# Kernel optimization log

Hardware: AMD Instinct MI355X
Metric: run time of the kernel (lower is better)

## Reference

```python
"""One layer of a hybrid bidirectional encoder trunk (parallel head groups, Hymba-style),
applied with the same weights to two request groups.

Inputs:  x_prompt (BATCH, SEQ, D_MODEL), x_sample (DEC_BATCH, DEC_SEQ, D_MODEL),
         mem_prompt (BATCH, MEM_TOKENS, D_MODEL), mem_sample (DEC_BATCH, MEM_TOKENS, D_MODEL),
         plus layer weights stacked over DEPTH.
Outputs: (y_prompt (BATCH, SEQ, D_MODEL), y_sample (DEC_BATCH, DEC_SEQ, D_MODEL)).

Per layer:
  h = x + W_out [ NA(q_a,k_a,v_a) || DiffAttn(rope(q_b), rope(k_b), v_b) ],  [q_a..v_b] = RMSNorm(x) W_in
  h = h + MemCrossAttn(RMSNorm(h), RMSNorm(mem))
  h = h + SwiGLU(RMSNorm(h))
followed by one final RMSNorm.
"""
import math
import jax, jax.numpy as jnp
from jax import lax
import numpy as np

D_MODEL = 2048
BATCH = 2
SEQ = 16384
DEPTH = 1
DEC_BATCH = 4
DEC_SEQ = 4096

GRID_W = 64
NA_HEADS = 8
NA_HD = 128
NA_WIN_ROWS = 8
NA_WIN_COLS = 16
DIFF_HEADS = 8
DIFF_DK = 64
DIFF_DV = 2 * DIFF_DK
Q_BLOCK = 128
ROPE_THETA = 10000.0
MEM_TOKENS = 256
MEM_HEADS = 4
MEM_HD = D_MODEL // MEM_HEADS
D_FF = ((8 * D_MODEL // 3 + 255) // 256) * 256
NA_W = NA_HEADS * NA_HD
DIFF_QK_W = DIFF_HEADS * 2 * DIFF_DK
DIFF_V_W = DIFF_HEADS * DIFF_DV
MIX_W = NA_W + DIFF_V_W
IN_W = 3 * NA_W + 2 * DIFF_QK_W + DIFF_V_W
RMS_EPS = 1e-6
SUBLN_EPS = 1e-5


def rms_norm(x, g, eps=RMS_EPS):
    xf = x.astype(jnp.float32)
    y = xf * lax.rsqrt(jnp.mean(xf * xf, axis=-1, keepdims=True) + eps)
    return (y * g.astype(jnp.float32)).astype(x.dtype)


def rotary_tables(T):
    inv = 1.0 / (ROPE_THETA ** (jnp.arange(0, DIFF_DK, 2, dtype=jnp.float32) / DIFF_DK))
    ang = jnp.arange(T, dtype=jnp.float32)[:, None] * inv[None, :]
    ang = jnp.concatenate([ang, ang], axis=-1)
    return jnp.cos(ang), jnp.sin(ang)


def apply_rope(x, cos, sin):
    c = cos[None, :, None, None, :]
    s = sin[None, :, None, None, :]
    xf = x.astype(jnp.float32)
    x1, x2 = jnp.split(xf, 2, axis=-1)
    rot = jnp.concatenate([-x2, x1], axis=-1)
    return (xf * c + rot * s).astype(x.dtype)


def neighbourhood_attention(q, k, v, rpb):
    """2-D neighbourhood attention. q,k,v: (B, T, NA_HEADS, NA_HD); rpb: (NA_HEADS, 2*NA_WIN_ROWS-1, 2*NA_WIN_COLS-1)."""
    B, T = q.shape[0], q.shape[1]
    rows = T // GRID_W
    wr = min(NA_WIN_ROWS, rows)
    q4 = q.reshape(B, rows, GRID_W, NA_HEADS, NA_HD)
    k4 = k.reshape(B, rows, GRID_W, NA_HEADS, NA_HD)
    v4 = v.reshape(B, rows, GRID_W, NA_HEADS, NA_HD)
    col_start = np.clip(np.arange(GRID_W) - NA_WIN_COLS // 2, 0, GRID_W - NA_WIN_COLS)
    col_idx = col_start[:, None] + np.arange(NA_WIN_COLS)[None, :]
    dc_idx = col_idx - np.arange(GRID_W)[:, None] + (NA_WIN_COLS - 1)
    scale = NA_HD ** -0.5

    def row_block(r):
        rs = jnp.clip(r - wr // 2, 0, rows - wr)
        q_r = lax.dynamic_index_in_dim(q4, r, axis=1, keepdims=False)
        k_rows = lax.dynamic_slice_in_dim(k4, rs, wr, axis=1)
        v_rows = lax.dynamic_slice_in_dim(v4, rs, wr, axis=1)
        k_win = k_rows[:, :, col_idx]
        v_win = v_rows[:, :, col_idx]
        dr_idx = rs + jnp.arange(wr) - r + (NA_WIN_ROWS - 1)
        bias = rpb[:, dr_idx[None, :, None], dc_idx[:, None, :]]
        s = jnp.einsum('bchd,bicjhd->bhcij', q_r, k_win).astype(jnp.float32) * scale
        s = s + bias.astype(jnp.float32)[None]
        p = jax.nn.softmax(s.reshape(B, NA_HEADS, GRID_W, wr * NA_WIN_COLS), axis=-1)
        p = p.reshape(B, NA_HEADS, GRID_W, wr, NA_WIN_COLS).astype(v.dtype)
        return jnp.einsum('bhcij,bicjhd->bchd', p, v_win)

    out = lax.map(row_block, jnp.arange(rows, dtype=jnp.int32))
    return out.transpose(1, 0, 2, 3, 4).reshape(B, T, NA_W)


def differential_attention(q, k, v, lam, g_subln, lam_init):
    """q,k: (B, T, H, 2, DIFF_DK) (already rotated); v: (B, T, H, DIFF_DV)."""
    B, T = q.shape[0], q.shape[1]
    nblk = T // Q_BLOCK
    scale = DIFF_DK ** -0.5
    qb = q.reshape(B, nblk, Q_BLOCK, DIFF_HEADS, 2, DIFF_DK).transpose(1, 0, 2, 3, 4, 5)

    def q_block(qi):
        s = jnp.einsum('bqhsd,bkhsd->bhsqk', qi, k).astype(jnp.float32) * scale
        p = jax.nn.softmax(s, axis=-1)
        a = (p[:, :, 0] - lam * p[:, :, 1]).astype(v.dtype)
        return jnp.einsum('bhqk,bkhd->bqhd', a, v)

    o = lax.map(q_block, qb).transpose(1, 0, 2, 3, 4).reshape(B, T, DIFF_HEADS, DIFF_DV)
    o = rms_norm(o, g_subln, eps=SUBLN_EPS) * (1.0 - lam_init)
    return o.reshape(B, T, DIFF_V_W)


def memory_cross_attention(h, mem, g_x, g_mem, w_mq, w_mkv, w_mo):
    B, T = h.shape[0], h.shape[1]
    M = mem.shape[1]
    hn = rms_norm(h, g_x)
    mn = rms_norm(mem, g_mem)
    q = (hn @ w_mq).reshape(B, T, MEM_HEADS, MEM_HD)
    kv = mn @ w_mkv
    k = kv[..., :D_MODEL].reshape(B, M, MEM_HEADS, MEM_HD)
    v = kv[..., D_MODEL:].reshape(B, M, MEM_HEADS, MEM_HD)
    s = jnp.einsum('bqhd,bkhd->bhqk', q, k).astype(jnp.float32) * (MEM_HD ** -0.5)
    p = jax.nn.softmax(s, axis=-1).astype(v.dtype)
    o = jnp.einsum('bhqk,bkhd->bqhd', p, v).reshape(B, T, D_MODEL)
    return o @ w_mo


def swiglu_ffn(h, g_ffn, w_gate_up, w_down):
    hn = rms_norm(h, g_ffn)
    gu = hn @ w_gate_up
    gate, up = gu[..., :D_FF], gu[..., D_FF:]
    return (jax.nn.silu(gate) * up) @ w_down


def encoder_trunk(x, mem, g_mix, w_in, rpb, lam_q1, lam_k1, lam_q2, lam_k2, g_subln, w_out,
                  g_xattn, g_mem, w_mq, w_mkv, w_mo, g_ffn, w_gate_up, w_down, g_final):
    B, T = x.shape[0], x.shape[1]
    cos, sin = rotary_tables(T)
    splits = [NA_W, 2 * NA_W, 3 * NA_W, 3 * NA_W + DIFF_QK_W, 3 * NA_W + 2 * DIFF_QK_W]
    for l in range(DEPTH):
        lam_init = 0.8 - 0.6 * math.exp(-0.3 * l)
        xn = rms_norm(x, g_mix[l])
        proj = xn @ w_in[l]
        na_q, na_k, na_v, df_q, df_k, df_v = jnp.split(proj, splits, axis=-1)
        na_o = neighbourhood_attention(
            na_q.reshape(B, T, NA_HEADS, NA_HD),
            na_k.reshape(B, T, NA_HEADS, NA_HD),
            na_v.reshape(B, T, NA_HEADS, NA_HD), rpb[l])
        df_q = apply_rope(df_q.reshape(B, T, DIFF_HEADS, 2, DIFF_DK), cos, sin)
        df_k = apply_rope(df_k.reshape(B, T, DIFF_HEADS, 2, DIFF_DK), cos, sin)
        lam = (jnp.exp(jnp.sum(lam_q1[l].astype(jnp.float32) * lam_k1[l].astype(jnp.float32)))
               - jnp.exp(jnp.sum(lam_q2[l].astype(jnp.float32) * lam_k2[l].astype(jnp.float32)))
               + lam_init)
        df_o = differential_attention(df_q, df_k, df_v.reshape(B, T, DIFF_HEADS, DIFF_DV),
                                      lam, g_subln[l], lam_init)
        x = x + jnp.concatenate([na_o, df_o], axis=-1) @ w_out[l]
        x = x + memory_cross_attention(x, mem, g_xattn[l], g_mem[l], w_mq[l], w_mkv[l], w_mo[l])
        x = x + swiglu_ffn(x, g_ffn[l], w_gate_up[l], w_down[l])
    return rms_norm(x, g_final)


def setup_inputs(seed: int = 0) -> dict:
    key = jax.random.key(seed)
    ks = jax.random.split(key, 24)
    f32 = jnp.float32

    def w(k, shape, fan_in):
        return jax.random.normal(k, shape, f32) * (fan_in ** -0.5)

    def gain(k, shape):
        return 1.0 + 0.01 * jax.random.normal(k, shape, f32)

    return {
        "x_prompt": jax.random.normal(ks[0], (BATCH, SEQ, D_MODEL), f32),
        "x_sample": jax.random.normal(ks[1], (DEC_BATCH, DEC_SEQ, D_MODEL), f32),
        "mem_prompt": jax.random.normal(ks[2], (BATCH, MEM_TOKENS, D_MODEL), f32),
        "mem_sample": jax.random.normal(ks[3], (DEC_BATCH, MEM_TOKENS, D_MODEL), f32),
        "g_mix": gain(ks[4], (DEPTH, D_MODEL)),
        "w_in": w(ks[5], (DEPTH, D_MODEL, IN_W), D_MODEL),
        "rpb": 0.1 * jax.random.normal(ks[6], (DEPTH, NA_HEADS, 2 * NA_WIN_ROWS - 1, 2 * NA_WIN_COLS - 1), f32),
        "lam_q1": 0.1 * jax.random.normal(ks[7], (DEPTH, DIFF_DK), f32),
        "lam_k1": 0.1 * jax.random.normal(ks[8], (DEPTH, DIFF_DK), f32),
        "lam_q2": 0.1 * jax.random.normal(ks[9], (DEPTH, DIFF_DK), f32),
        "lam_k2": 0.1 * jax.random.normal(ks[10], (DEPTH, DIFF_DK), f32),
        "g_subln": gain(ks[11], (DEPTH, DIFF_DV)),
        "w_out": w(ks[12], (DEPTH, MIX_W, D_MODEL), MIX_W),
        "g_xattn": gain(ks[13], (DEPTH, D_MODEL)),
        "g_mem": gain(ks[14], (DEPTH, D_MODEL)),
        "w_mq": w(ks[15], (DEPTH, D_MODEL, D_MODEL), D_MODEL),
        "w_mkv": w(ks[16], (DEPTH, D_MODEL, 2 * D_MODEL), D_MODEL),
        "w_mo": w(ks[17], (DEPTH, D_MODEL, D_MODEL), D_MODEL),
        "g_ffn": gain(ks[18], (DEPTH, D_MODEL)),
        "w_gate_up": w(ks[19], (DEPTH, D_MODEL, 2 * D_FF), D_MODEL),
        "w_down": w(ks[20], (DEPTH, D_FF, D_MODEL), D_FF),
        "g_final": gain(ks[21], (D_MODEL,)),
    }


def reference(x_prompt, x_sample, mem_prompt, mem_sample, g_mix, w_in, rpb, lam_q1, lam_k1,
              lam_q2, lam_k2, g_subln, w_out, g_xattn, g_mem, w_mq, w_mkv, w_mo, g_ffn,
              w_gate_up, w_down, g_final):
    y_prompt = encoder_trunk(x_prompt, mem_prompt, g_mix, w_in, rpb, lam_q1, lam_k1, lam_q2, lam_k2,
                             g_subln, w_out, g_xattn, g_mem, w_mq, w_mkv, w_mo, g_ffn,
                             w_gate_up, w_down, g_final)
    y_sample = encoder_trunk(x_sample, mem_sample, g_mix, w_in, rpb, lam_q1, lam_k1, lam_q2, lam_k2,
                             g_subln, w_out, g_xattn, g_mem, w_mq, w_mkv, w_mo, g_ffn,
                             w_gate_up, w_down, g_final)
    return (y_prompt, y_sample)
```

## Files before the change

### kernel.hip

```cpp
#include <hip/hip_runtime.h>
#include <hip/hip_cooperative_groups.h>
#include <cstdio>
#include <cstdint>
namespace cg = cooperative_groups;

#ifndef MK_MULTI
#define MK_MULTI 0
#endif

#define LAS __attribute__((address_space(3)))
typedef unsigned short bf16_t;
typedef short bf16x8 __attribute__((ext_vector_type(8)));
typedef short s16x4 __attribute__((ext_vector_type(4)));
typedef float f32x2 __attribute__((ext_vector_type(2)));
typedef float f32x4 __attribute__((ext_vector_type(4)));
typedef float f32x16 __attribute__((ext_vector_type(16)));
typedef unsigned u32x2 __attribute__((ext_vector_type(2)));
typedef unsigned u32x4 __attribute__((ext_vector_type(4)));

constexpr int DM = 2048, TP = 16384, TS = 4096, NP = 2 * TP, NS = 4 * TS, MT = NP + NS;
constexpr int INW = 6144, DFF = 5632, NGU = 2 * DFF, MEMT = 256, NMEM = 6 * MEMT, NSW = 1024;
constexpr float RMS_EPS = 1e-6f, SUBLN_EPS = 1e-5f, LOG2E = 1.4426950408889634f;
constexpr float NA_QS = 0.08838834764831845f * LOG2E, DF_QS = 0.125f * LOG2E, MEM_QS = 0.04419417382415922f * LOG2E;
constexpr float LAM_INIT = 0.2f;

constexpr size_t MiB = 1u << 20;
constexpr size_t WS_SS = 0, WS_RS0 = 6 * MiB, WS_ROPE = 7 * MiB, WS_WIN = 11 * MiB, WS_WOUT = 35 * MiB, WS_WMQ = 43 * MiB, WS_WMO = 51 * MiB,
                 WS_WMKV = 59 * MiB, WS_WGU = 75 * MiB, WS_WDN = 119 * MiB, WS_MN = 141 * MiB, WS_KB = 147 * MiB, WS_VB = 153 * MiB,
                 WS_WQK = 159 * MiB, WS_WVO = 183 * MiB, WS_O1 = 207 * MiB, WS_XB = 239 * MiB, WS_BIG = 431 * MiB, WS_END = 1007 * MiB;
constexpr size_t WS_BAR = 6 * MiB + 512 * 1024;
constexpr size_t WS_H1B = WS_BIG, WS_S = WS_BIG + 192 * MiB, WS_P = WS_BIG + 384 * MiB, WS_ACT = WS_BIG;

constexpr int LDS_BYTES = 147456, NTHREADS = 512;

__device__ __forceinline__ unsigned cvt_pk_bf16(float lo, float hi) { unsigned r; asm volatile("v_cvt_pk_bf16_f32 %0, %1, %2" : "=v"(r) : "v"(lo), "v"(hi)); return r; }
__device__ __forceinline__ unsigned f2bf(float f) { unsigned u = __builtin_bit_cast(unsigned, f); return (u + 0x7fffu + ((u >> 16) & 1u)) >> 16; }
__device__ __forceinline__ unsigned pk2(float lo, float hi) { return f2bf(lo) | (f2bf(hi) << 16); }
__device__ __forceinline__ float wave_sum(float v) {
#pragma unroll
    for (int o = 1; o < 64; o <<= 1) v += __shfl_xor(v, o);
    return v;
}
__device__ __forceinline__ float wave_max(float v) {
#pragma unroll
    for (int o = 1; o < 64; o <<= 1) v = fmaxf(v, __shfl_xor(v, o));
    return v;
}
__device__ __forceinline__ int tid_l(int widk) { int t; asm volatile("v_mbcnt_lo_u32_b32 %0, -1, 0\n\tv_mbcnt_hi_u32_b32 %0, -1, %0\n\tv_or_b32 %0, %1, %0" : "=&v"(t) : "s"(widk << 6)); return t; }
__device__ __forceinline__ void grid_barrier(unsigned* ctr, unsigned target, int tid) {
    asm volatile("s_waitcnt vmcnt(0) lgkmcnt(0)" ::: "memory");
    __syncthreads();
    if (tid == 0) {
        __builtin_amdgcn_fence(__ATOMIC_RELEASE, "agent");
        asm volatile("s_waitcnt vmcnt(0)" ::: "memory");
        (void)__hip_atomic_fetch_add(ctr, 1u, __ATOMIC_RELAXED, __HIP_MEMORY_SCOPE_AGENT);
        unsigned spins = 0;
        while (__hip_atomic_load(ctr, __ATOMIC_RELAXED, __HIP_MEMORY_SCOPE_AGENT) < target && ++spins < (1u << 22)) __builtin_amdgcn_s_sleep(2);
        __builtin_amdgcn_fence(__ATOMIC_ACQUIRE, "agent");
        asm volatile("s_waitcnt vmcnt(0)" ::: "memory");
    }
    __syncthreads();
}
__device__ __forceinline__ int batch_of_pm(int pm) { return pm < 128 ? (pm >> 6) : 2 + ((pm - 128) >> 4); }

namespace pg8 {
constexpr int BM = 256, BK = 64, HALF = 128, HTB = HALF * BK * 2, STAGE_BYTES = 8 * HTB, NXCD = 8, WGM = 4;
__host__ __device__ __forceinline__ int lds_byte(int r, int c) { const int st = (r >> 4) * 2 + (c >> 5), rr = r & 15, cc = c & 31, ob = rr * 64 + cc * 2; return st * 1024 + (ob ^ (((ob >> 9) & 1) << 5)); }
__host__ __device__ __forceinline__ void stage_rc(int b, int& R, int& C) { const int st = b / 1024, sb = b % 1024, swz = sb ^ (((sb >> 9) & 1) << 5); R = (st >> 1) * 16 + swz / 64; C = (st & 1) * 32 + (swz % 64) / 2; }
__host__ __device__ __forceinline__ int perm32(int rho) { const int n = rho >> 4, i = rho & 15; return 8 * (i >> 2) + 4 * n + (i & 3); }

struct Unit { int pm, pn, z; };

__device__ __forceinline__ void tile_decode(int wgid, int nM, int nN, int& pm, int& pn) {
    const int nwg = nM * nN;
    { const int q = nwg / NXCD, r = nwg % NXCD, xcd = wgid % NXCD, off = wgid / NXCD; wgid = (xcd < r ? xcd * (q + 1) : r * (q + 1) + (xcd - r) * q) + off; }
    const int nig = WGM * nN, gid = wgid / nig, fm = gid * WGM, gsz = (nM - fm) < WGM ? (nM - fm) : WGM;
    pm = fm + ((wgid % nig) % gsz); pn = (wgid % nig) / gsz;
}
struct Sched {
    const char *A0, *B0, *A1, *B1; int nM0, nN0, n0, nM1, n1; size_t tA, tB, bstride; int G, c;
    __device__ __forceinline__ bool next(int i, Unit& u) const {
        int L = i * G + c;
        if (L < n0) { tile_decode(L, nM0, nN0, u.pm, u.pn); u.z = 0; return true; }
        L -= n0; if (L < n1) { u.pm = L % nM1; u.pn = L / nM1; u.z = 1; return true; }
        return false;
    }
    __device__ __forceinline__ const char* abase(const Unit& u) const { return (u.z ? A1 : A0) + (size_t)u.pm * tA; }
    __device__ __forceinline__ const char* bbase(const Unit& u) const { return (u.z ? B1 : B0) + (size_t)u.pn * tB + (bstride ? (size_t)batch_of_pm(u.pm) * bstride : (size_t)0); }
};
struct PreSched {
    const char *Kb, *Vb, *Wmq, *Wmo; int G, c;
    __device__ __forceinline__ bool next(int i, Unit& u) const { const int L = i * G + c; if (L >= 384) return false; u.z = L / 8; const int t = L & 7; if (u.z < 24) { u.pm = 0; u.pn = t; } else { u.pm = t; u.pn = 0; } return true; }
    __device__ __forceinline__ const char* abase(const Unit& u) const { const int zz = u.z % 24, b = zz >> 2, h = zz & 3;
        return u.z < 24 ? Kb + ((size_t)(b * 256) * DM + h * 512) * 2 : Wmo + ((size_t)(u.pm * 256) * DM + h * 512) * 2; }
    __device__ __forceinline__ const char* bbase(const Unit& u) const { const int zz = u.z % 24, b = zz >> 2, h = zz & 3;
        return u.z < 24 ? Wmq + ((size_t)(u.pn * 256) * DM + h * 512) * 2 : Vb + ((size_t)(b * 256) * DM + h * 512) * 2; }
};

template <class Epi, class SchedT, bool ALIGN_EPI, bool SP2>
__device__ __forceinline__ void gemm_phase(LAS unsigned char* lds, const int widk, const int K, const int ld, const SchedT& S, const Epi& E) {
    const int tid = tid_l(widk), wid = __builtin_amdgcn_readfirstlane(tid >> 6), lane = tid & 63, wr = wid >> 2, wc = wid & 3, fr = lane & 15, fq = lane >> 4;
    const int nt = K / BK;
    unsigned voffA[2], voffB[2];
#pragma unroll
    for (int i = 0; i < 2; ++i) { int R, C; stage_rc(tid * 16 + i * 8192, R, C); const int Rb = Epi::PERM ? ((R & ~31) + perm32(R & 31)) : R;
        voffA[i] = (unsigned)(R * ld + C) * 2u; voffB[i] = (unsigned)(Rb * ld + C) * 2u; }
    const size_t kstep = (size_t)(BK * 2);
    const size_t hstep = (size_t)HALF * ld * 2;
    const unsigned ldsw = (unsigned)wid * 1024u;
    const int aoff = lds_byte(wr * 64 + fr, fq * 8), boff = lds_byte(wc * 32 + fr, fq * 8);
#define PG8_SA(b, h) (((b) * 2 + (h)) * HTB)
#define PG8_SB(b, h) ((4 + (b) * 2 + (h)) * HTB)
#define PG8_STAGE(bufoff, gbase, voff) do { _Pragma("unroll") for (int _i = 0; _i < 2; ++_i) \
        __builtin_amdgcn_global_load_lds((const unsigned*)((const char*)(gbase) + (voff)[_i]), (LAS unsigned*)(lds + (bufoff) + ldsw + _i * 8192), 16, 0, 0); } while (0)
#define PG8_LDA(dst, b, h) do { _Pragma("unroll") for (int m = 0; m < 4; ++m) _Pragma("unroll") for (int k = 0; k < 2; ++k) dst[m][k] = *(const LAS bf16x8*)(lds + PG8_SA(b, h) + aoff + m * 2048 + k * 1024); } while (0)
#define PG8_LDB(dst, b, h) do { _Pragma("unroll") for (int n = 0; n < 2; ++n) _Pragma("unroll") for (int k = 0; k < 2; ++k) dst[n][k] = *(const LAS bf16x8*)(lds + PG8_SB(b, h) + boff + n * 2048 + k * 1024); } while (0)
#define PG8_MMA(ai, bj, At, Bt) do { __builtin_amdgcn_s_setprio(1); _Pragma("unroll") for (int m = 0; m < 4; ++m) _Pragma("unroll") for (int n = 0; n < 2; ++n) _Pragma("unroll") for (int k = 0; k < 2; ++k) \
        acc[ai][bj][m][n] = __builtin_amdgcn_mfma_f32_16x16x32_bf16(Bt[n][k], At[m][k], acc[ai][bj][m][n], 0, 0, 0); __builtin_amdgcn_s_setprio(0); } while (0)
#define PG8_WAIT_V(n) asm volatile("s_waitcnt vmcnt(" #n ")" ::: "memory")
#define PG8_WAIT_L(n) asm volatile("s_waitcnt lgkmcnt(" #n ")" ::: "memory")
#define PG8_BAR __builtin_amdgcn_s_barrier()
#define PG8_SCHED __builtin_amdgcn_sched_barrier(0)
    Unit cur, nxt; int ui = 0;
    if (!S.next(0, cur)) return;
    f32x4 acc[2][2][4][2];
#pragma unroll
    for (int a = 0; a < 2; ++a)
#pragma unroll
        for (int b = 0; b < 2; ++b)
#pragma unroll
            for (int m = 0; m < 4; ++m)
#pragma unroll
                for (int n = 0; n < 2; ++n) acc[a][b][m][n] = (f32x4){0.f, 0.f, 0.f, 0.f};
    bf16x8 At[4][2], B0[2][2], B1[2][2];
    const char* cA = S.abase(cur); const char* cB = S.bbase(cur);
    if constexpr (SP2) {
        PG8_STAGE(PG8_SB(0, 0), cB, voffB); PG8_STAGE(PG8_SB(0, 1), cB + hstep, voffB); PG8_STAGE(PG8_SA(0, 0), cA, voffA); PG8_STAGE(PG8_SA(0, 1), cA + hstep, voffA);
        if (wr == 1) PG8_BAR;
        PG8_WAIT_V(2); PG8_BAR;
        PG8_STAGE(PG8_SB(1, 0), cB + kstep, voffB); PG8_STAGE(PG8_SA(1, 0), cA + kstep, voffA); PG8_STAGE(PG8_SB(1, 1), cB + hstep + kstep, voffB);
        PG8_WAIT_V(6); PG8_BAR;
    } else {
        PG8_STAGE(PG8_SB(0, 0), cB, voffB); PG8_STAGE(PG8_SA(0, 0), cA, voffA); PG8_STAGE(PG8_SB(0, 1), cB + hstep, voffB); PG8_STAGE(PG8_SA(0, 1), cA + hstep, voffA);
        if (wr == 1) PG8_BAR;
        PG8_WAIT_V(4); PG8_BAR;
        PG8_STAGE(PG8_SB(1, 0), cB + kstep, voffB); PG8_STAGE(PG8_SA(1, 0), cA + kstep, voffA); PG8_STAGE(PG8_SB(1, 1), cB + hstep + kstep, voffB);
        PG8_WAIT_V(6); PG8_BAR;
    }
    for (;;) {
        const bool has_next = S.next(ui + 1, nxt);
        const char* nA = has_next ? S.abase(nxt) : cA; const char* nB = has_next ? S.bbase(nxt) : cB;
        for (int t = 0; t < nt; t += 2) {
            const bool last = (t == nt - 2);
            const char* a1 = cA + (size_t)(t + 1) * kstep;
            const char* a2 = last ? nA : cA + (size_t)(t + 2) * kstep; const char* b2 = last ? nB : cB + (size_t)(t + 2) * kstep;
            const char* a3 = a2 + kstep; const char* b3 = b2 + kstep;
            if constexpr (SP2) {
            PG8_LDB(B0, 0, 0); PG8_LDB(B1, 0, 1); PG8_SCHED; PG8_LDA(At, 0, 0); PG8_STAGE(PG8_SA(1, 1), a1 + hstep, voffA);
            PG8_WAIT_V(8); PG8_WAIT_L(0); PG8_BAR; PG8_MMA(0, 0, At, B0); PG8_MMA(0, 1, At, B1); PG8_BAR; PG8_SCHED;
            PG8_LDA(At, 0, 1); PG8_STAGE(PG8_SB(0, 0), b2, voffB); PG8_STAGE(PG8_SB(0, 1), b2 + hstep, voffB); PG8_STAGE(PG8_SA(0, 0), a2, voffA);
            PG8_WAIT_V(8); PG8_WAIT_L(0); PG8_BAR; PG8_MMA(1, 0, At, B0); PG8_MMA(1, 1, At, B1); PG8_BAR; PG8_SCHED;
            PG8_LDB(B0, 1, 0); PG8_LDB(B1, 1, 1); PG8_SCHED; PG8_LDA(At, 1, 0); PG8_STAGE(PG8_SA(0, 1), a2 + hstep, voffA);
            PG8_WAIT_V(8); PG8_WAIT_L(0); PG8_BAR; PG8_MMA(0, 0, At, B0); PG8_MMA(0, 1, At, B1); PG8_BAR; PG8_SCHED;
            PG8_LDA(At, 1, 1); PG8_STAGE(PG8_SB(1, 0), b3, voffB); PG8_STAGE(PG8_SB(1, 1), b3 + hstep, voffB); PG8_STAGE(PG8_SA(1, 0), a3, voffA);
            PG8_WAIT_V(8); PG8_WAIT_L(0); PG8_BAR; PG8_MMA(1, 0, At, B0); PG8_MMA(1, 1, At, B1); PG8_BAR; PG8_SCHED;
            } else {
            PG8_LDB(B0, 0, 0); PG8_SCHED; PG8_LDA(At, 0, 0); PG8_STAGE(PG8_SA(1, 1), a1 + hstep, voffA);
            PG8_WAIT_L(8); PG8_BAR; PG8_WAIT_L(0); PG8_MMA(0, 0, At, B0); PG8_BAR; PG8_SCHED;
            PG8_LDB(B1, 0, 1); PG8_STAGE(PG8_SB(0, 0), b2, voffB);
            PG8_BAR; PG8_WAIT_L(0); PG8_MMA(0, 1, At, B1); PG8_BAR;
            PG8_LDA(At, 0, 1); PG8_STAGE(PG8_SA(0, 0), a2, voffA);
            PG8_BAR; PG8_WAIT_L(0); PG8_MMA(1, 0, At, B0); PG8_BAR; PG8_SCHED;
            PG8_STAGE(PG8_SB(0, 1), b2 + hstep, voffB);
            PG8_WAIT_V(6); PG8_BAR; PG8_MMA(1, 1, At, B1); PG8_BAR;
            PG8_LDB(B0, 1, 0); PG8_SCHED; PG8_LDA(At, 1, 0); PG8_STAGE(PG8_SA(0, 1), a2 + hstep, voffA);
            PG8_WAIT_L(8); PG8_BAR; PG8_WAIT_L(0); PG8_MMA(0, 0, At, B0); PG8_BAR; PG8_SCHED;
            PG8_LDB(B1, 1, 1); PG8_STAGE(PG8_SB(1, 0), b3, voffB);
            PG8_BAR; PG8_WAIT_L(0); PG8_MMA(0, 1, At, B1); PG8_BAR;
            PG8_LDA(At, 1, 1); PG8_STAGE(PG8_SA(1, 0), a3, voffA);
            PG8_BAR; PG8_WAIT_L(0); PG8_MMA(1, 0, At, B0); PG8_BAR; PG8_SCHED;
            PG8_STAGE(PG8_SB(1, 1), b3 + hstep, voffB);
            PG8_WAIT_V(6); PG8_BAR; PG8_MMA(1, 1, At, B1); PG8_BAR;
            }
        }
        if constexpr (ALIGN_EPI) { if (wr == 0) PG8_BAR; }
        E(acc, cur, wr, wc, fr, fq);
        if (!has_next) break;
#pragma unroll
        for (int a = 0; a < 2; ++a)
#pragma unroll
            for (int b = 0; b < 2; ++b)
#pragma unroll
                for (int m = 0; m < 4; ++m)
#pragma unroll
                    for (int n = 0; n < 2; ++n) acc[a][b][m][n] = (f32x4){0.f, 0.f, 0.f, 0.f};
        cur = nxt; cA = nA; cB = nB; ++ui;
        if constexpr (ALIGN_EPI) { if (wr == 1) PG8_BAR; }
    }
    PG8_WAIT_V(0);
    if constexpr (!ALIGN_EPI) { if (wr == 0) PG8_BAR; }
    PG8_BAR;
#undef PG8_SA
#undef PG8_SB
#undef PG8_STAGE
#undef PG8_LDA
#undef PG8_LDB
#undef PG8_MMA
#undef PG8_WAIT_V
#undef PG8_WAIT_L
#undef PG8_BAR
#undef PG8_SCHED
}
// ... 402 lines not shown
    bf16x8 qr[8];
#pragma unroll
    for (int d0 = 0; d0 < 8; ++d0) qr[d0] = *(const bf16x8*)(Qw + d0 * 16);
    float m_reg = -1e30f, l_reg = 0.f; f32x16 o[4];
#pragma unroll
    for (int d = 0; d < 4; ++d) o[d] = f32x16{};
#define NDMA(kr, b) do { const char* kt = (const char*)Kh + (size_t)(kr) * (64 * INW * 2); const char* vt = (const char*)Vh + (size_t)(kr) * (64 * INW * 2); \
        __builtin_amdgcn_global_load_lds((const unsigned*)(kt + kgo[0]), (LAS unsigned*)(ldsl + OFF_K + (b) * SHM_K + widu * 1024), 16, 0, 0); \
        __builtin_amdgcn_global_load_lds((const unsigned*)(kt + kgo[1]), (LAS unsigned*)(ldsl + OFF_K + (b) * SHM_K + widu * 1024 + 8192), 16, 0, 0); \
        __builtin_amdgcn_global_load_lds((const unsigned*)(vt + vgo[0]), (LAS unsigned*)(ldsl + (b) * SHM_V + widu * 1024), 16, 0, 0); \
        __builtin_amdgcn_global_load_lds((const unsigned*)(vt + vgo[1]), (LAS unsigned*)(ldsl + (b) * SHM_V + widu * 1024 + 8192), 16, 0, 0); } while (0)
    NDMA(klo, 0); asm volatile("s_waitcnt vmcnt(0)" ::: "memory"); __syncthreads();
#pragma unroll 1
    for (int kr = klo; kr < khi; ++kr) {
        const int b = (kr - klo) & 1;
        if (kr + 1 < khi) NDMA(kr + 1, b ^ 1);
        if (kr >= rsw && kr < rsw + 8) {
            f32x16 p0 = f32x16{}, p1 = f32x16{};
            const char* Ks = K_lds + b * SHM_K;
#pragma unroll
            for (int d0 = 0; d0 < 8; ++d0) { const int cb = (d0 * 16 + hi * 8) * 2;
                const bf16x8 b0 = *(const bf16x8*)(Ks + KSWZ128(r32, cb)); const bf16x8 b1 = *(const bf16x8*)(Ks + KSWZ128(32 + r32, cb));
                p0 = __builtin_amdgcn_mfma_f32_32x32x16_bf16(b0, qr[d0], p0, 0, 0, 0); p1 = __builtin_amdgcn_mfma_f32_32x32x16_bf16(b1, qr[d0], p1, 0, 0, 0); }
            const float* brow = rpbL + (kr - rq + 7) * 31;
#pragma unroll
            for (int r = 0; r < 16; ++r) {
                const int kc = crow(r, hi), kc2 = kc + 32;
                const int i0 = min(max(kc - c + 15, 0), 30), i1 = min(max(kc2 - c + 15, 0), 30);
                const float b0 = brow[i0], b1 = brow[i1];
                p0[r] = ((unsigned)(kc - cs) < 16u) ? p0[r] + b0 : -1e30f;
                p1[r] = ((unsigned)(kc2 - cs) < 16u) ? p1[r] + b1 : -1e30f;
            }
            float alpha; bf16x8 pa0, pa1, pa2, pa3;
            softmax_tile(p0, p1, m_reg, l_reg, alpha, pa0, pa1, pa2, pa3);
            ATT_RESC(alpha);
            pv_all(o, vb0 + b * SHM_V, pa0, pa1, pa2, pa3);
        }
        asm volatile("s_waitcnt vmcnt(0)" ::: "memory");
        __syncthreads();
    }
#undef NDMA
    if (hi == 0) li_l[r32] = l_reg;
    asm volatile("s_waitcnt lgkmcnt(0)" ::: "memory");
    bf16_t* stg = (bf16_t*)(lds + OFF_STG) + wid * 4096;
#pragma unroll
    for (int r = 0; r < 16; ++r) { const float rl = __builtin_amdgcn_rcpf(li_l[crow(r, hi)]);
#pragma unroll
        for (int d = 0; d < 4; ++d) stg[crow(r, hi) * 128 + d * 32 + r32] = (bf16_t)f2bf(o[d][r] * rl); }
    asm volatile("s_waitcnt lgkmcnt(0)" ::: "memory");
    bf16_t* gp = mix + (size_t)(rowbase + rq * 64 + 32 * (wid & 1) + (lane >> 4)) * DM + h * 128 + (lane & 15) * 8;
#pragma unroll
    for (int i = 0; i < 8; ++i) { const u32x4 v = *(const u32x4*)(stg + (i * 4 + (lane >> 4)) * 128 + (lane & 15) * 8); *(u32x4*)gp = v; gp += 4 * DM; }
    __syncthreads();
}
#undef SBAR
}

template <int MODE> __device__ __forceinline__ int dest_row(int n) {
    if (MODE == 1) { if (n < 3072 || n >= 5120) return n; const int d = n & 63, blk = n & ~63, nn = d >> 5, dd = d & 31; return blk + 32 * (dd >> 4) + 8 * ((dd >> 2) & 3) + 4 * nn + (dd & 3); }
    if (MODE == 2) { if (n < DFF) return 256 * (n >> 7) + (n & 127); const int n2 = n - DFF; return 256 * (n2 >> 7) + 128 + (n2 & 127); }
    return n;
}
template <int MODE> __device__ __forceinline__ void p0_transpose_item(const float* __restrict__ W, int K, int N, bf16_t* __restrict__ WT, const float* __restrict__ gain, LAS float* scr, int item, int lane) {
    const int nblk = N / 32, kb = item / nblk, nb = item % nblk, k0 = 64 * kb, n0 = 32 * nb;
#pragma unroll 8
    for (int i = 0; i < 32; ++i) { const int kk = 2 * i + (lane >> 5); const float g = gain ? gain[k0 + kk] : 1.0f; scr[kk * 33 + (lane & 31)] = W[(size_t)(k0 + kk) * N + n0 + (lane & 31)] * g; }
    asm volatile("s_waitcnt lgkmcnt(0)" ::: "memory");
    const int c = lane & 7;
#pragma unroll
    for (int j = 0; j < 4; ++j) { const int n = (lane >> 3) + 8 * j; const LAS float* s = scr + (8 * c) * 33 + n;
        u32x4 o; o.x = pk2(s[0 * 33], s[1 * 33]); o.y = pk2(s[2 * 33], s[3 * 33]); o.z = pk2(s[4 * 33], s[5 * 33]); o.w = pk2(s[6 * 33], s[7 * 33]);
        *(u32x4*)(WT + (size_t)dest_row<MODE>(n0 + n) * K + k0 + 8 * c) = o; }
    asm volatile("s_waitcnt lgkmcnt(0)" ::: "memory");
}
__device__ __forceinline__ float row_ssq(const float* xrow, int lane, f32x4 (&v)[8]) {
    const f32x4* xr = (const f32x4*)xrow + lane; float s = 0.f;
#pragma unroll
    for (int j = 0; j < 8; ++j) { v[j] = xr[64 * j]; s += (v[j][0] * v[j][0] + v[j][1] * v[j][1]) + (v[j][2] * v[j][2] + v[j][3] * v[j][3]); }
    return wave_sum(s);
}
__device__ __forceinline__ void sincos_d(double x, double& sn, double& cs) {
    const double k = __builtin_rint(x * 0.6366197723675814); const double r0 = __builtin_fma(-k, 1.5707963267948966, x); const double r = __builtin_fma(-k, 6.123233995736766e-17, r0);
    const double r2 = r * r;
    double s = -1.0 / 1307674368000.0; s = s * r2 + 1.0 / 6227020800.0; s = s * r2 - 1.0 / 39916800.0; s = s * r2 + 1.0 / 362880.0; s = s * r2 - 1.0 / 5040.0; s = s * r2 + 1.0 / 120.0; s = s * r2 - 1.0 / 6.0; s = s * r2 * r + r;
    double c = 1.0 / 20922789888000.0; c = c * r2 - 1.0 / 87178291200.0; c = c * r2 + 1.0 / 479001600.0; c = c * r2 - 1.0 / 3628800.0; c = c * r2 + 1.0 / 40320.0; c = c * r2 - 1.0 / 720.0; c = c * r2 + 1.0 / 24.0; c = c * r2 - 0.5; c = c * r2 + 1.0;
    const int q = ((int)k) & 3;
    sn = (q == 0) ? s : (q == 1) ? c : (q == 2) ? -s : -c;
    cs = (q == 0) ? c : (q == 1) ? -s : (q == 2) ? -c : s;
}

struct Args { const float* in[22]; float* out; unsigned char* ws; int ph_lo, ph_hi; };
constexpr int NPHASE = 10;

__global__ void __launch_bounds__(NTHREADS, 2) fwd_kernel(Args a) {
    extern __shared__ __attribute__((aligned(16))) unsigned char lds[];
    LAS unsigned char* ldsl = (LAS unsigned char*)lds;
    const int widk = __builtin_amdgcn_readfirstlane((int)(threadIdx.x >> 6));
    const int G = gridDim.x, bx = blockIdx.x, vcu = (G % 8 == 0) ? (bx % 8) * (G / 8) + bx / 8 : bx;
#define x_p (ap->in[0])
#define x_s (ap->in[1])
#define mem_p (ap->in[2])
#define mem_s (ap->in[3])
#define g_mix (ap->in[4])
#define w_in (ap->in[5])
#define rpb (ap->in[6])
#define lam_q1 (ap->in[7])
#define lam_k1 (ap->in[8])
#define lam_q2 (ap->in[9])
#define lam_k2 (ap->in[10])
#define g_subln (ap->in[11])
#define w_out (ap->in[12])
#define g_xattn (ap->in[13])
#define g_mem (ap->in[14])
#define w_mq (ap->in[15])
#define w_mkv (ap->in[16])
#define w_mo (ap->in[17])
#define g_ffn (ap->in[18])
#define w_gu (ap->in[19])
#define w_dn (ap->in[20])
#define g_final (ap->in[21])
#define out (ap->out)
#define WSP() const __attribute__((address_space(4))) Args* ap = (const __attribute__((address_space(4))) Args*)__builtin_amdgcn_kernarg_segment_ptr(); asm volatile("" : "+s"(ap)); unsigned char* ws = ap->ws
#define SS ((float*)(ws + WS_SS))
#define RS0 ((float*)(ws + WS_RS0))
#define ROPE ((f32x2*)(ws + WS_ROPE))
#define WIN ((bf16_t*)(ws + WS_WIN))
#define WOUT ((bf16_t*)(ws + WS_WOUT))
#define WMQ ((bf16_t*)(ws + WS_WMQ))
#define WMO ((bf16_t*)(ws + WS_WMO))
#define WMKV ((bf16_t*)(ws + WS_WMKV))
#define WGU ((bf16_t*)(ws + WS_WGU))
#define WDN ((bf16_t*)(ws + WS_WDN))
#define MN ((bf16_t*)(ws + WS_MN))
#define KB ((bf16_t*)(ws + WS_KB))
#define VB ((bf16_t*)(ws + WS_VB))
#define WQK ((bf16_t*)(ws + WS_WQK))
#define WVO ((bf16_t*)(ws + WS_WVO))
#define O1S ((float*)(ws + WS_O1))
#define XB ((bf16_t*)(ws + WS_XB))
#define PROJ ((bf16_t*)(ws + WS_BIG))
#define H1B ((bf16_t*)(ws + WS_H1B))
#define SB ((float*)(ws + WS_S))
#define PB ((bf16_t*)(ws + WS_P))
#define ACT ((bf16_t*)(ws + WS_ACT))
#define MIX XB
#define H2B XB
    const int lo = a.ph_lo, hi_ph = a.ph_hi;
    if (lo < 0) cg::this_grid().sync();
#ifdef ONLY_PHASE
#define IN(k) ((k) == ONLY_PHASE && lo <= (k) && (k) < hi_ph)
#else
#define IN(k) (lo <= (k) && (k) < hi_ph)
#endif
    int nbar = 0;
#define SEAM(k) do { if (IN(k) && IN((k) + 1)) { WSP(); ++nbar; grid_barrier((unsigned*)(ws + WS_BAR), (unsigned)nbar * (unsigned)G, tid_l(widk)); } } while (0)
    const int NGW = G * 8;
#define TIDS() const int tid = tid_l(widk), lane = tid & 63, wave = __builtin_amdgcn_readfirstlane(tid >> 6), gw = vcu * 8 + wave; (void)lane; (void)gw

    if (IN(0)) { WSP(); TIDS();
        LAS float* scr = (LAS float*)(ldsl + wave * 16384);
        constexpr int I0 = (DM / 64) * (INW / 32), I1 = (DM / 64) * (DM / 32), I2 = I1, I3 = (DM / 64) * (4096 / 32), I4 = (DM / 64) * (NGU / 32), I5 = (DFF / 64) * (DM / 32);
        constexpr int NIT = I0 + I1 + I2 + I3 + I4 + I5;
        for (int it = gw; it < NIT; it += NGW) {
            int r = it;
            if (r < I0) { p0_transpose_item<1>(w_in, DM, INW, WIN, g_mix, scr, r, lane); continue; } r -= I0;
            if (r < I1) { p0_transpose_item<0>(w_out, DM, DM, WOUT, nullptr, scr, r, lane); continue; } r -= I1;
            if (r < I2) { p0_transpose_item<0>(w_mo, DM, DM, WMO, nullptr, scr, r, lane); continue; } r -= I2;
            if (r < I3) { p0_transpose_item<0>(w_mkv, DM, 4096, WMKV, nullptr, scr, r, lane); continue; } r -= I3;
            if (r < I4) { p0_transpose_item<2>(w_gu, DM, NGU, WGU, g_ffn, scr, r, lane); continue; } r -= I4;
            p0_transpose_item<0>(w_dn, DFF, DM, WDN, nullptr, scr, r, lane);
        }
        for (int k = gw; k < DM; k += NGW) { const float g = g_xattn[k]; const f32x4* src = (const f32x4*)(w_mq + (size_t)k * DM) + lane; u32x2* dst = (u32x2*)(WMQ + (size_t)k * DM) + lane;
#pragma unroll
            for (int j = 0; j < 8; ++j) { const f32x4 v = src[64 * j] * g; u32x2 w; w.x = pk2(v[0], v[1]); w.y = pk2(v[2], v[3]); dst[64 * j] = w; } }
        for (int m = gw; m < MT; m += NGW) { const float* xr = m < NP ? x_p + (size_t)m * DM : x_s + (size_t)(m - NP) * DM; f32x4 v[8];
            const float s = row_ssq(xr, lane, v); if (lane == 0) RS0[m] = 1.0f / sqrtf(s * (1.0f / DM) + RMS_EPS);
            u32x2* dst = (u32x2*)(XB + (size_t)m * DM) + lane;
#pragma unroll
            for (int j = 0; j < 8; ++j) { u32x2 w; w.x = pk2(v[j][0], v[j][1]); w.y = pk2(v[j][2], v[j][3]); dst[64 * j] = w; } }
        for (int m = gw; m < NMEM; m += NGW) { const float* xr = m < 512 ? mem_p + (size_t)m * DM : mem_s + (size_t)(m - 512) * DM; f32x4 v[8];
            const float s = row_ssq(xr, lane, v); const float rr = 1.0f / sqrtf(s * (1.0f / DM) + RMS_EPS);
            u32x2* dst = (u32x2*)(MN + (size_t)m * DM) + lane; const f32x4* gp = (const f32x4*)g_mem + lane;
#pragma unroll
            for (int j = 0; j < 8; ++j) { const f32x4 g = gp[64 * j]; u32x2 w; w.x = pk2(v[j][0] * rr * g[0], v[j][1] * rr * g[1]); w.y = pk2(v[j][2] * rr * g[2], v[j][3] * rr * g[3]); dst[64 * j] = w; } }
        for (int e = vcu * NTHREADS + tid; e < TP * 32; e += G * NTHREADS) { const int t = e >> 5, dd = e & 31;
            double pw = 1.0; for (int i = 0; i < dd; ++i) pw *= 1.333521432163324;
            const float inv = 1.0f / (float)pw; const float ang = (float)t * inv; double sn, cs; sincos_d((double)ang, sn, cs);
            ROPE[e] = (f32x2){(float)cs, (float)sn}; }
    }
    SEAM(0);

    if (IN(1)) { WSP();
        pg8::Sched S{(const char*)XB, (const char*)WIN, (const char*)MN, (const char*)WMKV, MT / 256, INW / 256, (MT / 256) * (INW / 256), NMEM / 256, (NMEM / 256) * 16,
                     (size_t)256 * DM * 2, (size_t)256 * DM * 2, 0, G, bx};
        pg8::EpiInProj E{PROJ, KB, VB, RS0, ROPE};
        pg8::gemm_phase<pg8::EpiInProj, pg8::Sched, true, true>(ldsl, widk, DM, DM, S, E);
    }
    SEAM(1);

    if (IN(2)) { WSP(); TIDS();
#if !defined(P2_PART) || P2_PART == 1
        { pg8::PreSched S{(const char*)KB, (const char*)VB, (const char*)WMQ, (const char*)WMO, G, bx}; pg8::EpiPre E{WQK, WVO};
          pg8::gemm_phase<pg8::EpiPre, pg8::PreSched, true, true>(ldsl, widk, 512, DM, S, E); }
#endif
        __syncthreads();
#if !defined(P2_PART) || P2_PART == 2
        for (int id = vcu; id < 1024 + 512; id += G) {
            const bool pr = id < 1024; const int i2 = pr ? id : id - 1024;
            const int rg = pr ? (i2 & 63) : (i2 & 15), h = pr ? ((i2 >> 6) & 7) : ((i2 >> 4) & 7), b = pr ? (i2 >> 9) : (i2 >> 7);
            att::na_unit(PROJ, MIX, rpb, pr ? b * TP : NP + b * TS, pr ? TP / 64 : TS / 64, h, rg, (char*)lds, widk);
        }
#endif
#if !defined(P2_PART) || P2_PART == 3
        float lam;
        { const float a1 = wave_sum(lam_q1[lane] * lam_k1[lane]), a2 = wave_sum(lam_q2[lane] * lam_k2[lane]); lam = __expf(a1) - __expf(a2) + LAM_INIT; lam = __builtin_bit_cast(float, __builtin_amdgcn_readfirstlane(__builtin_bit_cast(int, lam))); }
        float* o1s = O1S + (size_t)bx * 64 * NTHREADS;
#ifndef DIFF_REPS
#define DIFF_REPS 1
#endif
        for (int rep = 0; rep < DIFF_REPS; ++rep)
        for (int id = vcu; id < 1024 + 512; id += G) {
            const bool pr = id < 1024; const int i2 = pr ? id : id - 1024;
            const int qb = pr ? (i2 & 63) : (i2 & 15), bh = pr ? (i2 >> 6) : (i2 >> 4);
            att::diff_unit(PROJ, MIX, o1s, g_subln, lam, pr ? (bh >> 3) * TP : NP + (bh >> 3) * TS, pr ? TP : TS, bh & 7, qb, (char*)lds, widk);
        }
#endif
    }
    SEAM(2);

    if (IN(3)) { WSP();
        pg8::Sched S{(const char*)MIX, (const char*)WOUT, nullptr, nullptr, MT / 256, DM / 256, (MT / 256) * (DM / 256), 1, 0, (size_t)256 * DM * 2, (size_t)256 * DM * 2, 0, G, bx};
        pg8::EpiX E{x_p, x_s, H1B, SS};
        pg8::gemm_phase<pg8::EpiX, pg8::Sched, true, true>(ldsl, widk, DM, DM, S, E);
    }
    SEAM(3);

    if (IN(4)) { WSP();
        pg8::Sched S{(const char*)H1B, (const char*)WQK, nullptr, nullptr, MT / 256, NSW / 256, (MT / 256) * (NSW / 256), 1, 0, (size_t)256 * DM * 2, (size_t)256 * DM * 2, (size_t)NSW * DM * 2, G, bx};
        pg8::EpiSm E{PB, SS, ldsl + pg8::STAGE_BYTES};
        pg8::gemm_phase<pg8::EpiSm, pg8::Sched, true, true>(ldsl, widk, DM, DM, S, E);
    }
    SEAM(4);


    if (IN(6)) { WSP();
        pg8::Sched S{(const char*)PB, (const char*)WVO, nullptr, nullptr, MT / 256, DM / 256, (MT / 256) * (DM / 256), 1, 0, (size_t)256 * NSW * 2, (size_t)256 * NSW * 2, (size_t)DM * NSW * 2, G, bx};
        pg8::EpiResid E{nullptr, H1B, H2B, DM, SS};
        pg8::gemm_phase<pg8::EpiResid, pg8::Sched, true, true>(ldsl, widk, NSW, NSW, S, E);
    }
    SEAM(6);

    if (IN(7)) { WSP();
        pg8::Sched S{(const char*)H2B, (const char*)WGU, nullptr, nullptr, MT / 256, NGU / 256, (MT / 256) * (NGU / 256), 1, 0, (size_t)256 * DM * 2, (size_t)256 * DM * 2, 0, G, bx};
        pg8::EpiGU E{ACT, SS};
        pg8::gemm_phase<pg8::EpiGU, pg8::Sched, true, true>(ldsl, widk, DM, DM, S, E);
    }
    SEAM(7);

    if (IN(8)) { WSP();
        pg8::Sched S{(const char*)ACT, (const char*)WDN, nullptr, nullptr, MT / 256, DM / 256, (MT / 256) * (DM / 256), 1, 0, (size_t)256 * DFF * 2, (size_t)256 * DFF * 2, 0, G, bx};
        pg8::EpiResid E{nullptr, H2B, (bf16_t*)out + DM, 2 * DM, SS};
        pg8::gemm_phase<pg8::EpiResid, pg8::Sched, true, true>(ldsl, widk, DFF, DFF, S, E);
    }
    SEAM(8);

    if (IN(9)) { WSP(); TIDS();
        for (int m = gw; m < MT; m += NGW) {
            float sq = lane < 32 ? SS[(size_t)m * 32 + lane] : 0.f; sq = wave_sum(sq); const float rr = __builtin_amdgcn_rsqf(sq * (1.0f / DM) + RMS_EPS);
            const u32x2* hp = (const u32x2*)((const bf16_t*)out + (size_t)m * (2 * DM) + DM) + lane;
            u32x2 hv[8];
#pragma unroll
            for (int j = 0; j < 8; ++j) hv[j] = hp[64 * j];
            asm volatile("s_waitcnt vmcnt(0)" ::: "memory");
            f32x4* op = (f32x4*)(out + (size_t)m * DM) + lane; const f32x4* gp = (const f32x4*)g_final + lane;
#pragma unroll
            for (int j = 0; j < 8; ++j) { const f32x4 g = gp[64 * j];
                const f32x4 v = (f32x4){__uint_as_float(hv[j].x << 16), __uint_as_float(hv[j].x & 0xffff0000u), __uint_as_float(hv[j].y << 16), __uint_as_float(hv[j].y & 0xffff0000u)};
                op[64 * j] = v * rr * g; }
        }
    }
#undef IN
#undef SEAM
#undef TIDS
}
#undef x_p
#undef x_s
#undef mem_p
#undef mem_s
#undef g_mix
#undef w_in
#undef rpb
#undef lam_q1
#undef lam_k1
#undef lam_q2
#undef lam_k2
#undef g_subln
#undef w_out
#undef g_xattn
#undef g_mem
#undef w_mq
#undef w_mkv
#undef w_mo
#undef g_ffn
#undef w_gu
#undef w_dn
#undef g_final
#undef out
#undef WSP
#undef SS
#undef RS0
#undef ROPE
#undef WIN
#undef WOUT
#undef WMQ
#undef WMO
#undef WMKV
#undef WGU
#undef WDN
#undef MN
#undef KB
#undef VB
#undef WQK
#undef WVO
#undef O1S
#undef XB
#undef PROJ
#undef H1B
#undef SB
#undef PB
#undef ACT
#undef MIX
#undef H2B


extern "C" void kernel_launch(void* const* d_in, const int* in_sizes, int n_in, void* d_out, int out_size, void* d_ws, size_t ws_size, hipStream_t stream) {
    static int grid = 0;
    if (grid == 0) {
        if (n_in != 22 || out_size != MT * DM || ws_size < WS_END) { fprintf(stderr, "kernel_launch: unexpected shapes (n_in %d, out %d, ws %zu); nothing launched\n", n_in, out_size, ws_size); grid = -1; return; }
        int dev = 0, cus = 0, per_cu = 0;
        (void)hipGetDevice(&dev); (void)hipDeviceGetAttribute(&cus, hipDeviceAttributeMultiprocessorCount, dev);
        if (hipFuncSetAttribute((const void*)fwd_kernel, hipFuncAttributeMaxDynamicSharedMemorySize, LDS_BYTES) != hipSuccess) { fprintf(stderr, "kernel_launch: hipFuncSetAttribute failed\n"); grid = -1; return; }
        if (hipOccupancyMaxActiveBlocksPerMultiprocessor(&per_cu, (const void*)fwd_kernel, NTHREADS, LDS_BYTES) != hipSuccess || per_cu < 1) per_cu = 1;
        (void)hipGetLastError();
        grid = cus * per_cu;
    }
    if (grid < 0) return;
    Args a{};
    for (int i = 0; i < 22; ++i) a.in[i] = (const float*)d_in[i];
    a.out = (float*)d_out; a.ws = (unsigned char*)d_ws;
#if MK_MULTI
    for (int p = 0; p < NPHASE; ++p) { a.ph_lo = p; a.ph_hi = p + 1; hipLaunchKernelGGL(fwd_kernel, dim3(grid), dim3(NTHREADS), LDS_BYTES, stream, a); }
#else
    a.ph_lo = 0; a.ph_hi = NPHASE;
    (void)hipMemsetAsync((char*)d_ws + WS_BAR, 0, 256, stream);
    void* args[] = {&a};
    hipError_t e = hipLaunchCooperativeKernel((const void*)fwd_kernel, dim3(grid), dim3(NTHREADS), args, LDS_BYTES, stream);
    if (e != hipSuccess) fprintf(stderr, "cooperative launch failed: %s (grid %d)\n", hipGetErrorString(e), grid);
#endif
}
```

Measured before the change: 9.638 ms.

## Replace flat grid barrier with hierarchical per-XCD two-level barrier

Swaps the single global atomic-counter grid barrier between phases for a two-level barrier. Blocks first arrive on a per-XCD counter, and only the last arriver on each XCD touches a top-level counter and generation word. Each block's XCC id comes from a hardware register, and arrival counts per XCD are registered at kernel start. The aim is to cut contention and cross-die atomic traffic on one counter, at the cost of more complex logic, timeout fallbacks and a larger memset of the barrier area.

```diff
diff --git a/kernel.hip b/kernel.hip
--- a/kernel.hip
+++ b/kernel.hip
@@ -58,6 +58,57 @@
         while (__hip_atomic_load(ctr, __ATOMIC_RELAXED, __HIP_MEMORY_SCOPE_AGENT) < target && ++spins < (1u << 22)) __builtin_amdgcn_s_sleep(2);
         __builtin_amdgcn_fence(__ATOMIC_ACQUIRE, "agent");
         asm volatile("s_waitcnt vmcnt(0)" ::: "memory");
+    }
+    __syncthreads();
+}
+#define XB_TMO      128
+#define XB_XCNT(j)  (256  + 64 * (j))
+#define XB_XSUB(j)  (1280 + 64 * (j))
+#define XB_XGEN(j)  (2304 + 64 * (j))
+#define XB_TOP      3328
+#define XB_TOPGEN   3392
+#define XCD_BAR_WORDS 3456
+#define XB_SPIN_CAP (1u << 20)
+__device__ __forceinline__ unsigned xb_ld(unsigned* p)              { return __hip_atomic_load(p, __ATOMIC_RELAXED, __HIP_MEMORY_SCOPE_AGENT); }
+__device__ __forceinline__ unsigned xb_add(unsigned* p, unsigned v) { return __hip_atomic_fetch_add(p, v, __ATOMIC_RELAXED, __HIP_MEMORY_SCOPE_AGENT); }
+__device__ __forceinline__ unsigned xb_xcc_id() { return (unsigned)__builtin_amdgcn_s_getreg((3 << 11) | 20) & 0xFu; }
+#define XB_SPIN(cond, bar) do { unsigned _sp = 0; while (cond) { __builtin_amdgcn_s_sleep(1); \
+    if ((++_sp & 255u) == 0u) { if (xb_ld(&(bar)[XB_TMO])) break; if (_sp > XB_SPIN_CAP) { (void)xb_add(&(bar)[XB_TMO], 1u); break; } } } } while (0)
+__device__ __forceinline__ void xcd_barrier_complete(unsigned* bar, unsigned x, unsigned G, unsigned& nloc, unsigned& nx) {
+    unsigned sum, cnt, mine, sp = 0u;
+    for (;;) {
+        sum = 0u; cnt = 0u; mine = 0u;
+#pragma unroll
+        for (unsigned j = 0; j < 16; ++j) { const unsigned c = xb_ld(&bar[XB_XCNT(j)]); sum += c; cnt += (c > 0u) ? 1u : 0u; mine = (j == x) ? c : mine; }
+        if (sum == G) break;
+        __builtin_amdgcn_s_sleep(1);
+        if ((++sp & 255u) == 0u) { if (xb_ld(&bar[XB_TMO])) break; if (sp > XB_SPIN_CAP) { (void)xb_add(&bar[XB_TMO], 1u); break; } }
+    }
+    nloc = mine > 0u ? mine : 1u; nx = cnt > 0u ? cnt : 1u;
+}
+__device__ __forceinline__ void xcd_barrier(unsigned* bar, unsigned x, unsigned G, volatile LAS unsigned* st, int tid) {
+    asm volatile("s_waitcnt vmcnt(0) lgkmcnt(0)" ::: "memory");
+    __syncthreads();
+    if (tid == 0) {
+        unsigned nloc = st[0], nx = st[1];
+        if (nloc == 0u) { xcd_barrier_complete(bar, x, G, nloc, nx); st[0] = nloc; st[1] = nx; }
+        const unsigned old = xb_add(&bar[XB_XSUB(x)], 1u);
+        const unsigned gen = old / nloc;
+        if (old + 1u == (gen + 1u) * nloc) {
+            __builtin_amdgcn_fence(__ATOMIC_RELEASE, "agent");
+            asm volatile("s_waitcnt vmcnt(0)" ::: "memory");
+            const unsigned og = xb_add(&bar[XB_TOP], 1u);
+            const unsigned tg = og / nx;
+            if (og + 1u == (tg + 1u) * nx) (void)xb_add(&bar[XB_TOPGEN], 1u);
+            else XB_SPIN(xb_ld(&bar[XB_TOPGEN]) == tg, bar);
+            __builtin_amdgcn_fence(__ATOMIC_ACQUIRE, "agent");
+            (void)xb_add(&bar[XB_XGEN(x)], 1u);
+            asm volatile("s_waitcnt vmcnt(0)" ::: "memory");
+        } else {
+            XB_SPIN(xb_ld(&bar[XB_XGEN(x)]) == gen, bar);
+            __builtin_amdgcn_fence(__ATOMIC_ACQUIRE, "agent");
+            asm volatile("s_waitcnt vmcnt(0)" ::: "memory");
+        }
     }
     __syncthreads();
 }
@@ -766,8 +817,12 @@
 #else
 #define IN(k) (lo <= (k) && (k) < hi_ph)
 #endif
-    int nbar = 0;
-#define SEAM(k) do { if (IN(k) && IN((k) + 1)) { WSP(); ++nbar; grid_barrier((unsigned*)(ws + WS_BAR), (unsigned)nbar * (unsigned)G, tid_l(widk)); } } while (0)
+    volatile LAS unsigned* xst = (volatile LAS unsigned*)(ldsl + LDS_BYTES - 64);
+    const unsigned xcc = __builtin_amdgcn_readfirstlane((int)xb_xcc_id());
+    { const int t0 = tid_l(widk); if (t0 < 2) xst[t0] = 0u;
+      if (t0 == 0 && hi_ph - lo > 1) { const __attribute__((address_space(4))) Args* ap0 = (const __attribute__((address_space(4))) Args*)__builtin_amdgcn_kernarg_segment_ptr(); (void)xb_add((unsigned*)(ap0->ws + WS_BAR) + XB_XCNT(xcc), 1u); }
+      __syncthreads(); }
+#define SEAM(k) do { if (IN(k) && IN((k) + 1)) { WSP(); xcd_barrier((unsigned*)(ws + WS_BAR), xcc, (unsigned)G, xst, tid_l(widk)); } } while (0)
     const int NGW = G * 8;
 #define TIDS() const int tid = tid_l(widk), lane = tid & 63, wave = __builtin_amdgcn_readfirstlane(tid >> 6), gw = vcu * 8 + wave; (void)lane; (void)gw
 
@@ -966,7 +1021,7 @@
     for (int p = 0; p < NPHASE; ++p) { a.ph_lo = p; a.ph_hi = p + 1; hipLaunchKernelGGL(fwd_kernel, dim3(grid), dim3(NTHREADS), LDS_BYTES, stream, a); }
 #else
     a.ph_lo = 0; a.ph_hi = NPHASE;
-    (void)hipMemsetAsync((char*)d_ws + WS_BAR, 0, 256, stream);
+    (void)hipMemsetAsync((char*)d_ws + WS_BAR, 0, 16384, stream);
     void* args[] = {&a};
     hipError_t e = hipLaunchCooperativeKernel((const void*)fwd_kernel, dim3(grid), dim3(NTHREADS), args, LDS_BYTES, stream);
     if (e != hipSuccess) fprintf(stderr, "cooperative launch failed: %s (grid %d)\n", hipGetErrorString(e), grid);
```

After: 9.541 ms. No clear change (-1.0%).
